# Performance work log

Measured on AMD Instinct MI355X. Metric: run time of the kernel, lower is better.

Reference implementation:

```python
import jax, jax.numpy as jnp
from jax import lax
import numpy as np

D_MODEL = 1024
BATCH = 4
SEQ = 8192
DEPTH = 4
DEC_BATCH = 32
DEC_SEQ = 16
PAST_LEN = 2048

CHUNK = 64
Q_BLOCK = 128
SB_BLOCK = 128
A_HEADS = 4
A_NOPE = 64
A_ROPE = 32
A_V = 128
A_KV_RANK = 256
ROPE_THETA = 10000.0
B_HEADS = 4
B_HEAD_DIM = 64
FORGET_BIAS_INIT = 2.0
C_HEADS = 4
C_HEAD_DIM = 64

A_WIDTH = A_HEADS * A_V
B_WIDTH = B_HEADS * B_HEAD_DIM
C_WIDTH = C_HEADS * C_HEAD_DIM
D_MIX = A_WIDTH + B_WIDTH + C_WIDTH
A_SCALE = (A_NOPE + A_ROPE) ** -0.5
B_SCALE = B_HEAD_DIM ** -0.5
C_SCALE = C_HEAD_DIM ** -0.5
IN_SIZES = (A_HEADS * A_NOPE, A_HEADS * A_ROPE, A_KV_RANK, A_ROPE,
            B_WIDTH, B_WIDTH, B_WIDTH, B_HEADS,
            C_WIDTH, C_WIDTH, C_WIDTH, D_MIX)
IN_COLS = int(sum(IN_SIZES))
IN_SPLITS = tuple(int(v) for v in np.cumsum(IN_SIZES)[:-1])
GROUP_SPLITS = (A_WIDTH, A_WIDTH + B_WIDTH)
NORM_EPS = 1e-6
NEG_INF = -1e30


def rmsnorm(x, g):
    xf = x.astype(jnp.float32)
    y = xf * lax.rsqrt(jnp.mean(xf * xf, axis=-1, keepdims=True) + NORM_EPS)
    return (y * g.astype(jnp.float32)).astype(x.dtype)


def rope(x, pos):
    half = x.shape[-1] // 2
    inv = ROPE_THETA ** (-jnp.arange(half, dtype=jnp.float32) / half)
    ang = pos.astype(jnp.float32)[:, None] * inv[None, :]
    ang = ang.reshape((ang.shape[0],) + (1,) * (x.ndim - 3) + (half,))
    cos, sin = jnp.cos(ang), jnp.sin(ang)
    xf = x.astype(jnp.float32)
    x1, x2 = xf[..., :half], xf[..., half:]
    return jnp.concatenate([x1 * cos - x2 * sin, x1 * sin + x2 * cos], axis=-1).astype(x.dtype)


def exclusive_suffix_sum(lk):
    L = lk.shape[-1]
    nk = -(-L // SB_BLOCK)
    pad = nk * SB_BLOCK - L
    lkp = jnp.pad(lk, ((0, 0), (0, 0), (0, 0), (0, pad))).reshape(lk.shape[:3] + (nk, SB_BLOCK))
    idx = jnp.arange(SB_BLOCK)
    tri = (idx[:, None] > idx[None, :]).astype(lk.dtype)
    within = jnp.einsum('bhqnj,js->bhqns', lkp, tri)
    bidx = jnp.arange(nk)
    btri = (bidx[:, None] > bidx[None, :]).astype(lk.dtype)
    later = jnp.einsum('bhqm,mn->bhqn', jnp.sum(lkp, axis=-1), btri)
    return (within + later[..., None]).reshape(lk.shape[:3] + (nk * SB_BLOCK,))[..., :L]


def project(h, pos, w_in, kv_norm, forget_bias):
    B, T, _ = h.shape
    (a_qn, a_qr, a_ckv, a_kr, b_q, b_k, b_v, b_f,
     c_q, c_k, c_v, gate) = jnp.split(h @ w_in, IN_SPLITS, axis=-1)
    a_qn = a_qn.reshape(B, T, A_HEADS, A_NOPE)
    a_qr = rope(a_qr.reshape(B, T, A_HEADS, A_ROPE), pos)
    a_ckv = rmsnorm(a_ckv, kv_norm)
    a_kr = rope(a_kr, pos)
    b_q = b_q.reshape(B, T, B_HEADS, B_HEAD_DIM)
    b_k = b_k.reshape(B, T, B_HEADS, B_HEAD_DIM)
    b_v = b_v.reshape(B, T, B_HEADS, B_HEAD_DIM)
    b_logf = jax.nn.log_sigmoid(b_f.astype(jnp.float32) + forget_bias.astype(jnp.float32))
    c_q = c_q.reshape(B, T, C_HEADS, C_HEAD_DIM)
    c_k = c_k.reshape(B, T, C_HEADS, C_HEAD_DIM)
    c_v = c_v.reshape(B, T, C_HEADS, C_HEAD_DIM)
    return (a_qn, a_qr, a_ckv, a_kr, b_q, b_k, b_v, b_logf, c_q, c_k, c_v, gate)


def attend_block(queries, keys, q_pos, k_pos):
    a_qn, a_qr, b_q, b_Fq, c_q = queries
    a_k, a_kr, a_v, b_k, b_v, b_Fk, c_k, c_v = keys
    B, Tq = a_qn.shape[0], a_qn.shape[1]
    s = (jnp.einsum('bqhd,bkhd->bhqk', a_qn, a_k)
         + jnp.einsum('bqhr,bkr->bhqk', a_qr, a_kr)).astype(jnp.float32)
    chunk_ok = (k_pos[None, :] // CHUNK) <= (q_pos[:, None] // CHUNK)
    p = jax.nn.softmax(jnp.where(chunk_ok, s, NEG_INF), axis=-1)
    o_a = jnp.einsum('bhqk,bkhd->bqhd', p.astype(a_v.dtype), a_v)
    causal = k_pos[None, :] <= q_pos[:, None]
    decay = jnp.transpose(b_Fq, (0, 2, 1))[:, :, :, None] - jnp.transpose(b_Fk, (0, 2, 1))[:, :, None, :]
    s = jnp.einsum('bqhd,bkhd->bhqk', b_q, b_k).astype(jnp.float32) + decay
    p = jax.nn.softmax(jnp.where(causal, s, NEG_INF), axis=-1)
    o_b = jnp.einsum('bhqk,bkhd->bqhd', p.astype(b_v.dtype), b_v)
    strict = k_pos[None, :] < q_pos[:, None]
    z = jnp.einsum('bqhd,bkhd->bhqk', c_q, c_k).astype(jnp.float32)
    log_keep = jnp.where(strict, jax.nn.log_sigmoid(-z), 0.0)
    log_after = exclusive_suffix_sum(log_keep)
    w = jnp.exp(jnp.where(strict, z + log_keep + log_after, NEG_INF))
    o_c = jnp.einsum('bhqk,bkhd->bqhd', w.astype(c_v.dtype), c_v)
    return jnp.concatenate([o_a.reshape(B, Tq, A_WIDTH), o_b.reshape(B, Tq, B_WIDTH),
                            o_c.reshape(B, Tq, C_WIDTH)], axis=-1)


def merge_groups(o, gate, out_norm, w_out):
    oa, ob, oc = jnp.split(o, GROUP_SPLITS, axis=-1)
    ga, gb, gc = jnp.split(out_norm, GROUP_SPLITS, axis=-1)
    normed = jnp.concatenate([rmsnorm(oa, ga), rmsnorm(ob, gb), rmsnorm(oc, gc)], axis=-1)
    return (normed * jax.nn.silu(gate)) @ w_out


def layer(x, pos, past, norm_pre, norm_post, w_in, kv_norm, w_uk, w_uv, forget_bias, out_norm, w_out):
    B, T, _ = x.shape
    h = rmsnorm(x, norm_pre)
    (a_qn, a_qr, a_ckv, a_kr, b_q, b_k, b_v, b_logf,
     c_q, c_k, c_v, gate) = project(h, pos, w_in, kv_norm, forget_bias)
    rows = (a_ckv, a_kr, b_k, b_v, b_logf, c_k, c_v)
    if past is None:
        full = rows
        k_pos = pos
    else:
        full = tuple(jnp.concatenate([pc.astype(r.dtype), r], axis=1) for pc, r in zip(past, rows))
        k_pos = jnp.arange(full[0].shape[1], dtype=jnp.int32)
    f_ckv, f_kr, f_bk, f_bv, f_logf, f_ck, f_cv = full
    a_k = jnp.einsum('bkr,rhd->bkhd', f_ckv, w_uk)
    a_v = jnp.einsum('bkr,rhd->bkhd', f_ckv, w_uv)
    F = lax.cumsum(f_logf.astype(jnp.float32), axis=1)
    Fq = F[:, F.shape[1] - T:]
    keys = (a_k, f_kr, a_v, f_bk, f_bv, F, f_ck, f_cv)
    queries = (a_qn * A_SCALE, a_qr * A_SCALE, b_q * B_SCALE, Fq, c_q * C_SCALE)
    if past is None:
        outs = []
        for i in range(T // Q_BLOCK):
            q0, q1 = i * Q_BLOCK, (i + 1) * Q_BLOCK
            outs.append(attend_block(tuple(t[:, q0:q1] for t in queries),
                                     tuple(t[:, :q1] for t in keys), pos[q0:q1], k_pos[:q1]))
        o = jnp.concatenate(outs, axis=1)
    else:
        o = attend_block(queries, keys, pos, k_pos)
    y = merge_groups(o, gate, out_norm, w_out)
    return x + rmsnorm(y, norm_post), rows


def setup_inputs(seed: int = 0) -> dict:
    key = jax.random.key(seed)
    ks = jax.random.split(key, 20)
    f32 = jnp.float32
    nrm = lambda k, shape, scale=1.0: scale * jax.random.normal(k, shape, f32)
    return {
        'x_prompt': nrm(ks[0], (BATCH, SEQ, D_MODEL)),
        'x_sample': nrm(ks[1], (DEC_BATCH, DEC_SEQ, D_MODEL)),
        'cache_mla_ckv': nrm(ks[2], (DEPTH, DEC_BATCH, PAST_LEN, A_KV_RANK)),
        'cache_mla_kpe': nrm(ks[3], (DEPTH, DEC_BATCH, PAST_LEN, A_ROPE)),
        'cache_fox_k': nrm(ks[4], (DEPTH, DEC_BATCH, PAST_LEN, B_HEADS, B_HEAD_DIM)),
        'cache_fox_v': nrm(ks[5], (DEPTH, DEC_BATCH, PAST_LEN, B_HEADS, B_HEAD_DIM)),
        'cache_fox_logf': jax.nn.log_sigmoid(FORGET_BIAS_INIT + nrm(ks[6], (DEPTH, DEC_BATCH, PAST_LEN, B_HEADS))),
        'cache_sb_k': nrm(ks[7], (DEPTH, DEC_BATCH, PAST_LEN, C_HEADS, C_HEAD_DIM)),
        'cache_sb_v': nrm(ks[8], (DEPTH, DEC_BATCH, PAST_LEN, C_HEADS, C_HEAD_DIM)),
        'norm_pre': 1.0 + nrm(ks[9], (DEPTH, D_MODEL), 0.05),
        'norm_post': 1.0 + nrm(ks[10], (DEPTH, D_MODEL), 0.05),
        'w_in': nrm(ks[11], (DEPTH, D_MODEL, IN_COLS), D_MODEL ** -0.5),
        'mla_kv_norm': 1.0 + nrm(ks[12], (DEPTH, A_KV_RANK), 0.05),
        'mla_w_uk': nrm(ks[13], (DEPTH, A_KV_RANK, A_HEADS, A_NOPE), A_KV_RANK ** -0.5),
        'mla_w_uv': nrm(ks[14], (DEPTH, A_KV_RANK, A_HEADS, A_V), A_KV_RANK ** -0.5),
        'fox_forget_bias': FORGET_BIAS_INIT + nrm(ks[15], (DEPTH, B_HEADS), 0.1),
        'out_norm': 1.0 + nrm(ks[16], (DEPTH, D_MIX), 0.05),
        'w_out': nrm(ks[17], (DEPTH, D_MIX, D_MODEL), D_MIX ** -0.5),
    }


def reference(x_prompt, x_sample, cache_mla_ckv, cache_mla_kpe, cache_fox_k, cache_fox_v,
              cache_fox_logf, cache_sb_k, cache_sb_v, norm_pre, norm_post, w_in, mla_kv_norm,
              mla_w_uk, mla_w_uv, fox_forget_bias, out_norm, w_out):
    past_len = cache_mla_ckv.shape[2]
    pos_p = jnp.arange(x_prompt.shape[1], dtype=jnp.int32)
    pos_s = past_len + jnp.arange(x_sample.shape[1], dtype=jnp.int32)
    xp, xs = x_prompt, x_sample
    rows_p, rows_s = [], []
    for l in range(DEPTH):
        wl = (norm_pre[l], norm_post[l], w_in[l], mla_kv_norm[l], mla_w_uk[l], mla_w_uv[l],
              fox_forget_bias[l], out_norm[l], w_out[l])
        xp, rp = layer(xp, pos_p, None, *wl)
        past = (cache_mla_ckv[l], cache_mla_kpe[l], cache_fox_k[l], cache_fox_v[l],
                cache_fox_logf[l], cache_sb_k[l], cache_sb_v[l])
        xs, rs = layer(xs, pos_s, past, *wl)
        rows_p.append(rp)
        rows_s.append(rs)
    st = lambda rows, i: jnp.stack([r[i] for r in rows], axis=0)
    return (xp, xs,
            st(rows_p, 0), st(rows_p, 1), st(rows_p, 2), st(rows_p, 3), st(rows_p, 4), st(rows_p, 5), st(rows_p, 6),
            st(rows_s, 0), st(rows_s, 1), st(rows_s, 2), st(rows_s, 3), st(rows_s, 4), st(rows_s, 5), st(rows_s, 6))
```

## Files before the change

### kernel.hip

```cpp
#include <hip/hip_runtime.h>
#include <cstdio>
#include <cstdint>
namespace pg8 {
#define PG8_LAS __attribute__((address_space(3)))
typedef unsigned short bf16_t;
typedef short bf16x8 __attribute__((ext_vector_type(8)));
typedef float f32x4 __attribute__((ext_vector_type(4)));
typedef unsigned u32x4 __attribute__((ext_vector_type(4)));
constexpr int BM = 256, BK = 64, HALF = 128, HTB = HALF * BK * 2  , STAGE_BYTES = 8 * HTB, NXCD = 8, WGM = 8;

__host__ __device__ __forceinline__ int lds_byte(int r, int c) { const int st = (r >> 4) * 2 + (c >> 5), rr = r & 15, cc = c & 31, ob = rr * 64 + cc * 2; return st * 1024 + (ob ^ (((ob >> 9) & 1) << 5)); }
__host__ __device__ __forceinline__ void stage_rc(int b, int& R, int& C) { const int st = b / 1024, sb = b % 1024, swz = sb ^ (((sb >> 9) & 1) << 5); R = (st >> 1) * 16 + swz / 64; C = (st & 1) * 32 + (swz % 64) / 2; }
__host__ __device__ __forceinline__ int perm32(int rho) { const int n = rho >> 4, i = rho & 15; return 8 * (i >> 2) + 4 * n + (i & 3); }

struct Unit { int pm, pn; };
struct Gemm { const bf16_t* A; const bf16_t* Bt; int M, N, K; };

struct StaticOrder {
    int nM, nN, nwg, G, c;
    __host__ __device__ void init(int M, int N, int G_, int c_) { nM = M / BM; nN = N / BM; nwg = nM * nN; G = G_; c = c_; }
    __host__ __device__ bool next(int i, Unit& u) const {
        const long L = (long)i * G + c; if (L >= nwg) return false;
        int wgid = (int)L; { const int q = nwg / NXCD, r = nwg % NXCD, xcd = wgid % NXCD, off = wgid / NXCD; wgid = (xcd < r ? xcd * (q + 1) : r * (q + 1) + (xcd - r) * q) + off; }
        const int nig = WGM * nN, gid = wgid / nig, fm = gid * WGM, gsz = (nM - fm) < WGM ? (nM - fm) : WGM;
// ... 190 lines not shown
            __builtin_amdgcn_fence(__ATOMIC_ACQUIRE, "agent");
            xb_add(&bar[XB_XGEN(b.x)], 1u);
            asm volatile("s_waitcnt vmcnt(0)" ::: "memory");
        } else {
            XB_SPIN(xb_ld(&bar[XB_XGEN(b.x)]) == gen, bar);
            __builtin_amdgcn_fence(__ATOMIC_ACQUIRE, "agent");
            asm volatile("s_waitcnt vmcnt(0)" ::: "memory");
        }
    }
    __syncthreads();
}

constexpr int D = 1024, NL = 4;
constexpr int PB = 4, PT = 8192, MP = PB * PT;
constexpr int SBN = 32, STN = 16, PAST = 2048, MS = SBN * STN;
constexpr int M = MP + MS;
constexpr int SKEYS = PAST + STN;
constexpr int SPITCH = 2112;
constexpr int KROWS = MP + SBN * SPITCH;
constexpr int M3 = M + SBN * PAST;
constexpr int NIN = 3236, NINP = 3328;
constexpr float EPS = 1e-6f;
constexpr float LOG2E = 1.4426950408889634f;
constexpr float QA_SC = 0.10206207261596575f * LOG2E, QB_SC = 0.125f * LOG2E, QC_SC = 0.125f * LOG2E;

constexpr size_t O_YP = 0, O_YS = O_YP + (size_t)MP * D, O_PCKV = O_YS + (size_t)MS * D, O_PKPE = O_PCKV + (size_t)NL * MP * 256, O_PFK = O_PKPE + (size_t)NL * MP * 32,
                 O_PFV = O_PFK + (size_t)NL * MP * 256, O_PLF = O_PFV + (size_t)NL * MP * 256, O_PSK = O_PLF + (size_t)NL * MP * 4, O_PSV = O_PSK + (size_t)NL * MP * 256,
                 O_SCKV = O_PSV + (size_t)NL * MP * 256, O_SKPE = O_SCKV + (size_t)NL * MS * 256, O_SFK = O_SKPE + (size_t)NL * MS * 32, O_SFV = O_SFK + (size_t)NL * MS * 256,
                 O_SLF = O_SFV + (size_t)NL * MS * 256, O_SSK = O_SLF + (size_t)NL * MS * 4, O_SSV = O_SSK + (size_t)NL * MS * 256, O_END = O_SSV + (size_t)NL * MS * 256;
static_assert(O_END == 209264640ull, "output size");

constexpr size_t MiB = 1u << 20;
constexpr size_t WS_CTL = 0, CTL_ZERO_BYTES = 1 * MiB;
constexpr size_t WS_ROPE = 1 * MiB, WS_WIN = 2 * MiB, WS_WUKV = 28 * MiB, WS_WOUT = 30 * MiB, WS_XN = 38 * MiB, WS_QA = 103 * MiB, WS_QB = 128 * MiB, WS_QC = 145 * MiB,
                 WS_GATE = 162 * MiB, WS_OP = 227 * MiB, WS_Y = 292 * MiB, WS_CKVB = 357 * MiB, WS_KA = 406 * MiB, WS_KR = 455 * MiB, WS_VA = 462 * MiB, WS_KB = 560 * MiB,
                 WS_VB = 609 * MiB, WS_KC = 658 * MiB, WS_VC = 707 * MiB, WS_LOGF = 756 * MiB, WS_FB = 758 * MiB, WS_SS = 760 * MiB, WS_KR2 = 762 * MiB, WS_END = 769 * MiB;
static_assert(WS_WIN + (size_t)NL * NINP * D * 2 <= WS_WUKV && WS_WUKV + (size_t)NL * 768 * 256 * 2 <= WS_WOUT && WS_WOUT + (size_t)NL * D * D * 2 <= WS_XN, "ws map 1");
static_assert(WS_XN + (size_t)M * D * 2 <= WS_QA && WS_QA + (size_t)(M + 64) * 384 * 2 <= WS_QB && WS_QB + (size_t)(M + 64) * 256 * 2 <= WS_QC && WS_QC + (size_t)(M + 64) * 256 * 2 <= WS_GATE, "ws map 2");
static_assert(WS_GATE + (size_t)M * D * 2 <= WS_OP && WS_OP + (size_t)M * D * 2 <= WS_Y && WS_Y + (size_t)M * D * 2 <= WS_CKVB && WS_CKVB + (size_t)M3 * 256 * 2 <= WS_KA, "ws map 3");
static_assert(WS_KA + (size_t)KROWS * 256 * 2 <= WS_KR && WS_KR + (size_t)KROWS * 32 * 2 <= WS_VA && WS_VA + (size_t)KROWS * 512 * 2 <= WS_KB && WS_KB + (size_t)KROWS * 256 * 2 <= WS_VB, "ws map 4");
static_assert(WS_VB + (size_t)KROWS * 256 * 2 <= WS_KC && WS_KC + (size_t)KROWS * 256 * 2 <= WS_VC && WS_VC + (size_t)KROWS * 256 * 2 <= WS_LOGF && WS_LOGF + (size_t)KROWS * 16 <= WS_FB && WS_FB + (size_t)KROWS * 16 <= WS_SS && WS_SS + (size_t)M * 48 <= WS_END, "ws map 5");
constexpr int CW_QUEUE = 64;
constexpr int CW_KMAX = 512;
constexpr int CW_BAR = 4096;
constexpr int RING_BYTES = 131072, MISC_OFF = RING_BYTES, PTR_OFF = RING_BYTES + 256, SCR_OFF = RING_BYTES + 512, LDS_BYTES = 147456;

typedef unsigned short bf16_t;
typedef short bf16x8 __attribute__((ext_vector_type(8)));
typedef short s16x4 __attribute__((ext_vector_type(4)));
typedef float f32x4 __attribute__((ext_vector_type(4)));
typedef float f32x16 __attribute__((ext_vector_type(16)));
typedef unsigned u32x4 __attribute__((ext_vector_type(4)));
typedef unsigned u32x2 __attribute__((ext_vector_type(2)));
typedef float f32x2_t __attribute__((ext_vector_type(2)));
typedef __bf16 bf16x2_t __attribute__((ext_vector_type(2)));
__device__ __forceinline__ unsigned cvtpk(float lo, float hi) { f32x2_t v = {lo, hi}; bf16x2_t b = __builtin_convertvector(v, bf16x2_t); return __builtin_bit_cast(unsigned, b); }
__device__ __forceinline__ float bf_lo(unsigned w) { return __uint_as_float(w << 16); }
__device__ __forceinline__ float bf_hi(unsigned w) { return __uint_as_float(w & 0xffff0000u); }
__device__ __forceinline__ float wave_sum(float v) {
#pragma unroll
    for (int o = 1; o < 64; o <<= 1) v += __shfl_xor(v, o);
    return v;
}
__device__ __forceinline__ float half_swap_sum(float v) { auto rr = __builtin_amdgcn_permlane32_swap(__float_as_uint(v), __float_as_uint(v), false, false); return __uint_as_float(rr[0]) + __uint_as_float(rr[1]); }
__device__ __forceinline__ float half_swap_max(float v) { auto rr = __builtin_amdgcn_permlane32_swap(__float_as_uint(v), __float_as_uint(v), false, false); return fmaxf(__uint_as_float(rr[0]), __uint_as_float(rr[1])); }
// ... 440 lines not shown
#undef MX3
                rm = half_swap_max(rm);
                const bool first = (j == wjmax);
                if (first || __any(rm > 8.0f)) {
                    const float dl = first ? rm : fmaxf(rm, 0.f);
                    mrun += dl;
#pragma unroll
                    for (int i = 0; i < 16; ++i) { s0[i] -= dl; s1[i] -= dl; }
                    const float cin = (TYPE == 1 ? fq : 0.f) - mrun;
#pragma unroll
                    for (int i = 0; i < 16; ++i) negc[i] = cin;
                    if (!first) { const float f = __builtin_amdgcn_exp2f(-dl); lrun *= f;
#pragma unroll
                        for (int d = 0; d < NDB; ++d)
#pragma unroll
                            for (int i = 0; i < 16; ++i) o[d][i] *= f; }
                }
                f32x2_t ls2 = {0.f, 0.f};
#pragma unroll
                for (int i = 0; i < 16; ++i) { s0[i] = __builtin_amdgcn_exp2f(s0[i]); s1[i] = __builtin_amdgcn_exp2f(s1[i]); }
#pragma unroll
                for (int i = 0; i < 16; i += 2) { ls2 += (f32x2_t){s0[i], s0[i + 1]}; ls2 += (f32x2_t){s1[i], s1[i + 1]}; }
                lrun += ls2[0] + ls2[1];
                if (TYPE == 1 && j > 0) { const float fnext = WSP(const float, WS_FB)[(size_t)(krow0 + 64 * j - 1) * 4 + h]; wdone = __all(bound + (fq - fnext) - mrun < -150.0f); }
            } else {
                f32x16 lk0, lk1;
#pragma unroll
                for (int i = 0; i < 16; ++i) {
                    const float z0 = s0[i], z1 = s1[i];
                    const float sp0 = fmaxf(z0, 0.f) + __builtin_amdgcn_logf(1.0f + __builtin_amdgcn_exp2f(-fabsf(z0))), sp1 = fmaxf(z1, 0.f) + __builtin_amdgcn_logf(1.0f + __builtin_amdgcn_exp2f(-fabsf(z1)));
                    lk0[i] = -sp0; lk1[i] = -sp1; s0[i] = z0 - sp0; s1[i] = z1 - sp1; }
                if (need_mask) {
#pragma unroll
                    for (int i = 0; i < 16; ++i) { const int k0 = kb0 + 16 * (i >> 3) + (i & 7), k1 = k0 + 32; const bool ok0 = k0 < qpos, ok1 = k1 < qpos;
                        lk0[i] = ok0 ? lk0[i] : 0.f; lk1[i] = ok1 ? lk1[i] : 0.f; s0[i] = ok0 ? s0[i] : -INFINITY; s1[i] = ok1 ? s1[i] : -INFINITY; } }
                f32x16 sf0, sf1; float gt[4];
#pragma unroll
                for (int a = 0; a < 2; ++a) { float r0 = 0.f, r1 = 0.f;
#pragma unroll
                    for (int e = 7; e >= 0; --e) { sf0[8 * a + e] = r0; r0 += lk0[8 * a + e]; sf1[8 * a + e] = r1; r1 += lk1[8 * a + e]; }
                    gt[a] = r0; gt[2 + a] = r1; }
                float pt[4], gs[4];
#pragma unroll
                for (int c = 0; c < 4; ++c) pt[c] = __shfl_xor(gt[c], 32);
                float later = 0.f;
#pragma unroll
                for (int c = 3; c >= 0; --c) { gs[c] = later + (hh == 0 ? pt[c] : 0.f); later += gt[c] + pt[c]; }
#pragma unroll
                for (int i = 0; i < 16; ++i) { s0[i] = __builtin_amdgcn_exp2f(s0[i] + sf0[i] + gs[i >> 3] + carry); s1[i] = __builtin_amdgcn_exp2f(s1[i] + sf1[i] + gs[2 + (i >> 3)] + carry); }
                carry += later;
                wdone = __all(carry < -160.0f);
            }
            bf16x8 pk[4]; pk[0] = pack8(s0, 0); pk[1] = pack8(s0, 8); pk[2] = pack8(s1, 0); pk[3] = pack8(s1, 8);
            {
#pragma unroll
                for (int d = 0; d < NDB; ++d) {
                    if (d + 1 < NDB) {
#pragma unroll
                        for (int ks = 0; ks < 4; ++ks) { vl[(d + 1) & 1][ks] = tr_rd(Vb + vrd + (16 * ks) * VP + 64 * (d + 1)); vh[(d + 1) & 1][ks] = tr_rd(Vb + vrd + (16 * ks + 4) * VP + 64 * (d + 1)); } }
                    __builtin_amdgcn_sched_barrier(0);

#pragma unroll
                    for (int ks = 0; ks < 4; ++ks) { const bf16x8 vf = __builtin_shufflevector(vl[d & 1][ks], vh[d & 1][ks], 0, 1, 2, 3, 4, 5, 6, 7); o[d] = MFMA32(vf, pk[ks], o[d]); }

                    __builtin_amdgcn_sched_barrier(0);
                }
            }
        }
        if (TYPE != 0 && lane == 0) flags[8 * (buf ^ 1) + wid] = wdone ? 1u : 0u;
        if (j > 0) ATT_STORE(buf ^ 1);
    }
    __syncthreads();
    if (wave_on) {
        float inv = 1.0f;
        if (TYPE != 2) { const float lt = half_swap_sum(lrun); inv = 1.0f / lt; }
        float ssq = 0.f;
#pragma unroll
        for (int d = 0; d < NDB; ++d)
#pragma unroll
            for (int i = 0; i < 16; ++i) { o[d][i] *= inv; ssq += o[d][i] * o[d][i]; }
        ssq = half_swap_sum(ssq);
        const bool rowok = 32 * wid + r32 < nq;
        if (rowok) {
            if (hh == 0) WSP(float, WS_SS)[(size_t)qrow * 12 + TYPE * 4 + h] = ssq;
            const int col0 = (TYPE == 0 ? 0 : TYPE == 1 ? 512 : 768) + h * DV + 4 * hh;
#pragma unroll
            for (int d = 0; d < NDB; ++d) { u32x2 gw[4];
#pragma unroll
                for (int g = 0; g < 4; ++g) gw[g] = *(const u32x2*)(WSP(const bf16_t, WS_GATE) + (size_t)qrow * D + col0 + 32 * d + 8 * g);
#pragma unroll
                for (int g = 0; g < 4; ++g) { u32x2 w; w.x = cvtpk(o[d][4 * g] * bf_lo(gw[g].x), o[d][4 * g + 1] * bf_hi(gw[g].x)); w.y = cvtpk(o[d][4 * g + 2] * bf_lo(gw[g].y), o[d][4 * g + 3] * bf_hi(gw[g].y));
                    *(u32x2*)(WSP(bf16_t, WS_OP) + (size_t)qrow * D + col0 + 32 * d + 8 * g) = w; } }
        }
    }
#undef ATT_LOAD
#undef ATT_STORE
}

template <int TYPE>
__device__ __forceinline__ void sample_octet(unsigned char* ws, float* out, LAS unsigned char* lds, int l, int oct) {
    constexpr int DQK = TYPE == 0 ? 96 : 64, DV = TYPE == 0 ? 128 : 64, NS = DQK / 16, NDB = DV / 32, VP = TYPE == 0 ? 320 : 192;
    constexpr int NT = 65;
    const int tid = fresh_tid(), lane = tid & 63, wid = __builtin_amdgcn_readfirstlane(tid >> 6), r32 = lane & 31, hh = lane >> 5;
    const int unit = oct * 8 + wid, sb = unit >> 2, h = unit & 3;
    LAS unsigned char* Vl = lds + wid * 10240;
    const int krow0 = MP + sb * SPITCH, qrow = MP + sb * STN + min(r32, STN - 1), qpos = PAST + r32;
    bf16x8 qf[NS];
    { const bf16_t* qp = TYPE == 0 ? WSP(const bf16_t, WS_QA) + (size_t)qrow * 384 + h * 96 : (TYPE == 1 ? WSP(const bf16_t, WS_QB) : WSP(const bf16_t, WS_QC)) + (size_t)qrow * 256 + h * 64;
#pragma unroll
      for (int s = 0; s < NS; ++s) qf[s] = *(const bf16x8*)(qp + 16 * s + 8 * hh); }
    float fq = 0.f; if (TYPE == 1) fq = WSP(const float, WS_FB)[(size_t)(krow0 + min(qpos, SKEYS - 1)) * 4 + h];
    const int pir = (r32 & ~12) | ((r32 & 4) << 1) | ((r32 & 8) >> 1);
    const float* kc = nullptr; const float* vc = nullptr; const float* kn = nullptr; const float* vn = nullptr;
    if (TYPE != 0) { const size_t cb = ((size_t)l * SBN + sb) * PAST * 256 + h * 64, nb = ((size_t)l * MS + sb * STN) * 256 + h * 64;
        kc = inp(lds, TYPE == 1 ? 4 : 7) + cb; vc = inp(lds, TYPE == 1 ? 5 : 8) + cb; kn = out + (TYPE == 1 ? O_SFK : O_SSK) + nb; vn = out + (TYPE == 1 ? O_SFV : O_SSV) + nb; }
    const bf16_t* KAp = WSP(const bf16_t, WS_KA) + (size_t)krow0 * 256 + h * 64; const bf16_t* KRp = (const bf16_t*)(ws + kr_off(l)) + (size_t)krow0 * 32; const bf16_t* VAp = WSP(const bf16_t, WS_VA) + (size_t)krow0 * 512 + h * 128;
    constexpr int NKR = TYPE == 0 ? NS : 2 * NS, NVR = 8;
    constexpr int PD = 1;
    u32x4 kraw[PD][NKR], vraw[PD][NVR]; float fkr[2][2] = {{0.f, 0.f}, {0.f, 0.f}};
// ... 54 lines not shown
            f32x16 lk0; \
            _Pragma("unroll") for (int i = 0; i < 16; ++i) { const float z0 = s0[i]; const float sp0 = fmaxf(z0, 0.f) + __builtin_amdgcn_logf(1.0f + __builtin_amdgcn_exp2f(-fabsf(z0))); lk0[i] = -sp0; s0[i] = z0 - sp0; } \
            if (need_mask) { \
                _Pragma("unroll") for (int i = 0; i < 16; ++i) { const int k0 = kb0 + 16 * (i >> 3) + (i & 7); const bool ok = k0 < qpos; lk0[i] = ok ? lk0[i] : 0.f; s0[i] = ok ? s0[i] : -INFINITY; } } \
            f32x16 sf0; float gt[2]; \
            _Pragma("unroll") for (int a = 0; a < 2; ++a) { float r0 = 0.f; \
                _Pragma("unroll") for (int e = 7; e >= 0; --e) { sf0[8 * a + e] = r0; r0 += lk0[8 * a + e]; } \
                gt[a] = r0; } \
            float pt[2], gs[2]; \
            _Pragma("unroll") for (int c = 0; c < 2; ++c) pt[c] = __shfl_xor(gt[c], 32); \
            float later = 0.f; \
            _Pragma("unroll") for (int c = 1; c >= 0; --c) { gs[c] = later + (hh == 0 ? pt[c] : 0.f); later += gt[c] + pt[c]; } \
            _Pragma("unroll") for (int i = 0; i < 16; ++i) s0[i] = __builtin_amdgcn_exp2f(s0[i] + sf0[i] + gs[i >> 3] + carry); \
            carry += later; \
        } \
        bf16x8 pk[2]; pk[0] = pack8(s0, 0); pk[1] = pack8(s0, 8); \
        {     \
            s16x4 vl[NDB][2], vh[NDB][2]; \
            _Pragma("unroll") for (int d = 0; d < NDB; ++d) _Pragma("unroll") for (int ks = 0; ks < 2; ++ks) { vl[d][ks] = tr_rd(Vl + vrd + (16 * ks) * VP + 64 * d); vh[d][ks] = tr_rd(Vl + vrd + (16 * ks + 4) * VP + 64 * d); } \
             \
            _Pragma("unroll") for (int d = 0; d < NDB; ++d) _Pragma("unroll") for (int ks = 0; ks < 2; ++ks) { const bf16x8 vf = __builtin_shufflevector(vl[d][ks], vh[d][ks], 0, 1, 2, 3, 4, 5, 6, 7); o[d] = MFMA32(vf, pk[ks], o[d]); } \
             \
        } \
        if (TYPE == 2) done = __all(carry < -160.0f);        \
    } while (0)
    if (PD == 1) {
        SO_LOAD(NT - 1, 0);
        for (int t = NT - 1; t >= 0; --t) { SO_BODY(t, 0); }
    } else {
        SO_LOAD(NT - 1, 0); SO_LOAD(NT - 2, PD - 1);
        for (int t = NT - 1; t >= 0; t -= 2) {
            SO_BODY(t, 0); if (done) break;
            if (t >= 1) { SO_BODY(t - 1, PD - 1); if (done) break; }
        }
    }
#undef SO_BODY
#undef SO_LOAD
#undef F2B
    {
        float inv = 1.0f;
        if (TYPE != 2) { const float lt = half_swap_sum(lrun); inv = 1.0f / lt; }
        float ssq = 0.f;
#pragma unroll
        for (int d = 0; d < NDB; ++d)
#pragma unroll
            for (int i = 0; i < 16; ++i) { o[d][i] *= inv; ssq += o[d][i] * o[d][i]; }
        ssq = half_swap_sum(ssq);
        if (r32 < STN) {
            if (hh == 0) WSP(float, WS_SS)[(size_t)qrow * 12 + TYPE * 4 + h] = ssq;
            const int col0 = (TYPE == 0 ? 0 : TYPE == 1 ? 512 : 768) + h * DV + 4 * hh;
#pragma unroll
// ... 18 lines not shown
#pragma unroll
    for (int k = 0; k < 8; ++k) { const size_t q = (size_t)v * CV_CHUNKS + tid + 512 * k; a[k] = *(const f32x4*)(src + q * 8); b[k] = *(const f32x4*)(src + q * 8 + 4); }
#pragma unroll
    for (int k = 0; k < 8; ++k) { const int q = v * CV_CHUNKS + tid + 512 * k;
        bf16_t* dst; if (ckv) dst = WSP(bf16_t, WS_CKVB) + (size_t)M * 256 + (size_t)q * 8; else { const int per_b = PAST * 32 / 8, sb = q / per_b, rem = q % per_b; dst = (bf16_t*)(ws + kr_off(ln)) + (size_t)MP * 32 + (size_t)sb * SPITCH * 32 + (size_t)rem * 8; }
        u32x4 o; o.x = cvtpk(a[k][0], a[k][1]); o.y = cvtpk(a[k][2], a[k][3]); o.z = cvtpk(b[k][0], b[k][1]); o.w = cvtpk(b[k][2], b[k][3]); *(u32x4*)dst = o; }
}
__device__ __forceinline__ void weight_unit(unsigned char* ws, LAS unsigned char* lds, int ln, int u) {
    const int tid = fresh_tid(), lane = tid & 63, wid = __builtin_amdgcn_readfirstlane(tid >> 6);
    LAS float* scr = (LAS float*)(lds + wid * 16384);
    int r = u * 8 + wid;
    if (r < P0_I0) p0_item(ws, lds, 0, ln, r, scr, lane);
    else if (r < P0_I0 + P0_I1) p0_item(ws, lds, 1, ln, r - P0_I0, scr, lane);
    else p0_item(ws, lds, 2, ln, r - P0_I0 - P0_I1, scr, lane);
}
constexpr int NU_P = 32 * 16, NU_S = SBN * 4 / 8, NU_T = NU_P + NU_S, NU_ALL = 3 * NU_T;
__device__ __forceinline__ int q_fetch(unsigned* head, LAS int* slot) {
    __syncthreads();
    if (threadIdx.x == 0) *slot = (int)__hip_atomic_fetch_add(head, 1u, __ATOMIC_RELAXED, __HIP_MEMORY_SCOPE_AGENT);
    __syncthreads();
    return __builtin_amdgcn_readfirstlane(*slot);
}
template <int TYPE>
__device__ __forceinline__ void attn_prompt(unsigned char* ws, LAS unsigned char* lds, int l, int u) {
    const int qb = 31 - (u >> 4), bh = u & 15, b = bh >> 2, h = bh & 3;
    attn_unit<TYPE, false>(ws, lds, l, b * PT + qb * 256, 256, b * PT, qb * 256, PT, h);
}
__device__ __forceinline__ void p4_attention(unsigned char* ws, float* out, int l, LAS unsigned char* lds, int rep) {
    unsigned* head = (unsigned*)(ws + WS_CTL) + CW_QUEUE + 64 * l + 16 * rep; LAS int* slot = (LAS int*)(lds + MISC_OFF + 64);
#define NEXT_BEGIN() int nx_ = 0; if (threadIdx.x == 0) nx_ = (int)__hip_atomic_fetch_add(head, 1u, __ATOMIC_RELAXED, __HIP_MEMORY_SCOPE_AGENT)
#define NEXT_END() do { if (threadIdx.x == 0) *slot = nx_; __syncthreads(); u = __builtin_amdgcn_readfirstlane(*slot); } while (0)
    const int ncv = (l + 1 < NL) ? N_CV : 0, nwt = (l + 1 < NL) ? N_WT : 0;
    const int b0 = ncv, b1 = b0 + nwt, b2 = b1 + NU_S, b3 = b2 + NU_S, b4 = b3 + NU_S, b5 = b4 + NU_P, b6 = b5 + NU_P, b7 = b6 + NU_P;
    int u = q_fetch(head, slot);
    while (u < b0) { NEXT_BEGIN(); conv_unit(ws, lds, l + 1, u); NEXT_END(); }
    while (u < b1) { NEXT_BEGIN(); weight_unit(ws, lds, l + 1, u - b0); NEXT_END(); }
    while (u < b2) { NEXT_BEGIN(); sample_octet<0>(ws, out, lds, l, u - b1); NEXT_END(); }
    while (u < b3) { NEXT_BEGIN(); sample_octet<1>(ws, out, lds, l, u - b2); NEXT_END(); }
    while (u < b4) { NEXT_BEGIN(); sample_octet<2>(ws, out, lds, l, u - b3); NEXT_END(); }
    while (u < b5) { NEXT_BEGIN(); attn_prompt<0>(ws, lds, l, u - b4); NEXT_END(); }
    while (u < b6) { NEXT_BEGIN(); attn_prompt<1>(ws, lds, l, u - b5); NEXT_END(); }
    while (u < b7) { NEXT_BEGIN(); attn_prompt<2>(ws, lds, l, u - b6); NEXT_END(); }
#undef NEXT_BEGIN
#undef NEXT_END
}
constexpr int N_PHASES = 2 + 5 * NL;
__global__ void __launch_bounds__(512, 2) fwd(Params P) {
    extern __shared__ __attribute__((aligned(16))) unsigned char lds_raw[];
    LAS unsigned char* lds = (LAS unsigned char*)lds_raw;
    const int tid = threadIdx.x;
    if (tid < 64) ((LAS unsigned*)(lds + MISC_OFF))[tid] = 0u;
    if (tid < 18) ((LAS unsigned long long*)(lds + PTR_OFF))[tid] = (unsigned long long)P.in[tid];
    __syncthreads();
    unsigned char* const ws0 = P.ws; float* const out0 = P.out;
    unsigned* ctl = (unsigned*)(ws0 + WS_CTL);
    XcdBarrier bar = xcd_barrier_post(ctl + CW_BAR, (volatile LAS unsigned*)(lds + MISC_OFF + 32));
    const int lo = P.ph_lo, hi = P.ph_hi;
#ifndef PHM
#define PHM 0x7f
#endif
#ifndef REP_P1
#define REP_P1 1
#endif
#ifndef REP_P2
#define REP_P2 1
// ... 78 lines not shown
```

Measured before the change: 4.185 ms.

## Add ping-pong pipelined prompt attention, per-XCD work queues, looser early-exit thresholds

Adds a new prompt attention routine that keeps K/V in a three-slot LDS ring, splits waves into two lagged groups so QK and PV MFMAs of neighbouring tiles overlap, and lets workgroups stop together through shared flags. Prompt attention work moves from one global queue to per-XCD queues that each XCD drains first before stealing from the others, to improve L2 locality. The early-exit thresholds for forgetting and stick-breaking attention are raised from about -150/-160 to -40 in log2 space, and the sample path gains a break. Raising the exit threshold drops tail contributions below 2^-40, a small numerical approximation. The new control words must be zeroed by the existing control-area reset.

Result: faster. 3.936 ms (-5.9%).

```diff
diff --git a/kernel.hip b/kernel.hip
--- a/kernel.hip
+++ b/kernel.hip
@@ -236,6 +236,7 @@
 constexpr int NIN = 3236, NINP = 3328;
 constexpr float EPS = 1e-6f;
 constexpr float LOG2E = 1.4426950408889634f;
+constexpr float EXIT_LOG2 = -40.0f;
 constexpr float QA_SC = 0.10206207261596575f * LOG2E, QB_SC = 0.125f * LOG2E, QC_SC = 0.125f * LOG2E;
 
 constexpr size_t O_YP = 0, O_YS = O_YP + (size_t)MP * D, O_PCKV = O_YS + (size_t)MS * D, O_PKPE = O_PCKV + (size_t)NL * MP * 256, O_PFK = O_PKPE + (size_t)NL * MP * 32,
@@ -255,6 +256,7 @@
 static_assert(WS_KA + (size_t)KROWS * 256 * 2 <= WS_KR && WS_KR + (size_t)KROWS * 32 * 2 <= WS_VA && WS_VA + (size_t)KROWS * 512 * 2 <= WS_KB && WS_KB + (size_t)KROWS * 256 * 2 <= WS_VB, "ws map 4");
 static_assert(WS_VB + (size_t)KROWS * 256 * 2 <= WS_KC && WS_KC + (size_t)KROWS * 256 * 2 <= WS_VC && WS_VC + (size_t)KROWS * 256 * 2 <= WS_LOGF && WS_LOGF + (size_t)KROWS * 16 <= WS_FB && WS_FB + (size_t)KROWS * 16 <= WS_SS && WS_SS + (size_t)M * 48 <= WS_END, "ws map 5");
 constexpr int CW_QUEUE = 64;
+constexpr int CW_XQ = 1024;
 constexpr int CW_KMAX = 512;
 constexpr int CW_BAR = 4096;
 constexpr int RING_BYTES = 131072, MISC_OFF = RING_BYTES, PTR_OFF = RING_BYTES + 256, SCR_OFF = RING_BYTES + 512, LDS_BYTES = 147456;
@@ -741,7 +743,7 @@
 #pragma unroll
                 for (int i = 0; i < 16; i += 2) { ls2 += (f32x2_t){s0[i], s0[i + 1]}; ls2 += (f32x2_t){s1[i], s1[i + 1]}; }
                 lrun += ls2[0] + ls2[1];
-                if (TYPE == 1 && j > 0) { const float fnext = WSP(const float, WS_FB)[(size_t)(krow0 + 64 * j - 1) * 4 + h]; wdone = __all(bound + (fq - fnext) - mrun < -150.0f); }
+                if (TYPE == 1 && j > 0) { const float fnext = WSP(const float, WS_FB)[(size_t)(krow0 + 64 * j - 1) * 4 + h]; wdone = __all(bound + (fq - fnext) - mrun < EXIT_LOG2); }
             } else {
                 f32x16 lk0, lk1;
 #pragma unroll
@@ -768,7 +770,7 @@
 #pragma unroll
                 for (int i = 0; i < 16; ++i) { s0[i] = __builtin_amdgcn_exp2f(s0[i] + sf0[i] + gs[i >> 3] + carry); s1[i] = __builtin_amdgcn_exp2f(s1[i] + sf1[i] + gs[2 + (i >> 3)] + carry); }
                 carry += later;
-                wdone = __all(carry < -160.0f);
+                wdone = __all(carry < EXIT_LOG2);
             }
             bf16x8 pk[4]; pk[0] = pack8(s0, 0); pk[1] = pack8(s0, 8); pk[2] = pack8(s1, 0); pk[3] = pack8(s1, 8);
             {
@@ -814,6 +816,223 @@
     }
 #undef ATT_LOAD
 #undef ATT_STORE
+}
+
+template <int TYPE>
+__device__ __forceinline__ void attn_pp(unsigned char* ws, LAS unsigned char* lds, int l, int qrow0, int krow0, int qpos0, int h) {
+    constexpr int DQK = TYPE == 0 ? 96 : 64, DV = TYPE == 0 ? 128 : 64, NS = DQK / 16, NDB = DV / 32;
+    constexpr int KP = TYPE == 0 ? 208 : 144, VP = TYPE == 0 ? 320 : 192;
+    constexpr int KBYTES = 64 * KP, VBYTES = 64 * VP, OFF_V = 3 * KBYTES, OFF_F = OFF_V + 3 * VBYTES, OFF_FLAG = OFF_F + 3 * 256;
+    const int tid = fresh_tid(), lane = tid & 63, wid = __builtin_amdgcn_readfirstlane(tid >> 6), r32 = lane & 31, hh = lane >> 5;
+    const bool lag = wid >= 4;
+    const int qrow = qrow0 + 32 * wid + r32, qpos = qpos0 + 32 * wid + r32, qp_lo = qpos0 + 32 * wid, qp_hi = qp_lo + 31;
+    const int jmax = (qpos0 + 255) >> 6;
+    const int wjmax = TYPE == 0 ? (qp_lo >> 6) : TYPE == 1 ? (qp_hi >> 6) : ((qp_hi - 1) >> 6);
+    constexpr bool ASC = (TYPE == 0);
+#define PP_T(i) (ASC ? (i) : jmax - (i))
+    const size_t Kg = TYPE == 0 ? WS_KA : TYPE == 1 ? WS_KB : WS_KC, Vg = TYPE == 0 ? WS_VA : TYPE == 1 ? WS_VB : WS_VC;
+    constexpr int NKC = TYPE == 0 ? 2 : 1, NVC = TYPE == 0 ? 2 : 1;
+    unsigned ksrc[NKC]; int kdst[NKC]; unsigned vsrc[NVC]; int vdst[NVC];
+#pragma unroll
+    for (int r = 0; r < NKC; ++r) {
+        if (TYPE == 0) {
+            if (r == 0) { const int row = tid >> 3, c = tid & 7; ksrc[r] = (unsigned)(WS_KA + ((size_t)(krow0 + row) * 256 + h * 64 + c * 8) * 2); kdst[r] = row * KP + c * 16; }
+            else { const int row = (tid & 255) >> 2, c = tid & 3; ksrc[r] = (unsigned)(kr_off(l) + ((size_t)(krow0 + row) * 32 + c * 8) * 2); kdst[r] = row * KP + 128 + c * 16; } }
+        else { const int row = tid >> 3, c = tid & 7; ksrc[r] = (unsigned)(Kg + ((size_t)(krow0 + row) * 256 + h * 64 + c * 8) * 2); kdst[r] = row * KP + c * 16; }
+    }
+#pragma unroll
+    for (int r = 0; r < NVC; ++r) {
+        if (TYPE == 0) { const int row = tid >> 4, c = tid & 15; vsrc[r] = (unsigned)(WS_VA + ((size_t)(krow0 + row) * 512 + h * 128 + c * 8) * 2); vdst[r] = row * VP + c * 16; }
+        else { const int row = tid >> 3, c = tid & 7; vsrc[r] = (unsigned)(Vg + ((size_t)(krow0 + row) * 256 + h * 64 + c * 8) * 2); vdst[r] = row * VP + c * 16; }
+    }
+    constexpr unsigned kstepA = 64u * 256u * 2u, kstepR = 64u * 32u * 2u, vstep = 64u * (TYPE == 0 ? 512u : 256u) * 2u;
+    u32x4 kreg[NKC], vreg[NVC]; float freg = 0.f;
+#define PP_KLOAD(j) do { _Pragma("unroll") for (int r_ = 0; r_ < NKC; ++r_) kreg[r_] = *(const u32x4*)(ws + (ksrc[r_] + (unsigned)(j) * (r_ == 1 ? kstepR : kstepA))); \
+        if (TYPE == 1) freg = WSP(const float, WS_FB)[(size_t)(krow0 + 64 * (j) + lane) * 4 + h]; } while (0)
+#define PP_VLOAD(j) do { _Pragma("unroll") for (int r_ = 0; r_ < NVC; ++r_) vreg[r_] = *(const u32x4*)((ws + (size_t)r_ * 32 * 1024) + (vsrc[0] + (unsigned)(j) * vstep)); } while (0)
+#define PP_KSTORE(sl) do { LAS unsigned char* kb_ = lds + (sl) * KBYTES; \
+        _Pragma("unroll") for (int r_ = 0; r_ < NKC; ++r_) *(LAS u32x4*)(kb_ + kdst[r_]) = kreg[r_]; \
+        if (TYPE == 1) ((LAS float*)(lds + OFF_F))[(sl) * 64 + lane] = freg; } while (0)
+#define PP_VSTORE(sl) do { LAS unsigned char* vb_ = lds + OFF_V + (sl) * VBYTES; \
+        _Pragma("unroll") for (int r_ = 0; r_ < NVC; ++r_) *(LAS u32x4*)(vb_ + vdst[0] + r_ * 32 * VP) = vreg[r_]; } while (0)
+    bf16x8 qf[NS];
+    { const bf16_t* qp = TYPE == 0 ? WSP(const bf16_t, WS_QA) + (size_t)qrow * 384 + h * 96 : (TYPE == 1 ? WSP(const bf16_t, WS_QB) : WSP(const bf16_t, WS_QC)) + (size_t)qrow * 256 + h * 64;
+#pragma unroll
+      for (int s = 0; s < NS; ++s) qf[s] = *(const bf16x8*)(qp + 16 * s + 8 * hh); }
+    float fq = 0.f; if (TYPE == 1) fq = WSP(const float, WS_FB)[(size_t)(krow0 + qpos) * 4 + h];
+    float bound = INFINITY;
+    if (TYPE == 1) {
+        float qn = 0.f;
+#pragma unroll
+        for (int s = 0; s < NS; ++s)
+#pragma unroll
+            for (int e = 0; e < 8; ++e) { const float x = __uint_as_float((unsigned)(unsigned short)qf[s][e] << 16); qn += x * x; }
+        qn = half_swap_sum(qn);
+        const unsigned* km = WSP(const unsigned, WS_CTL) + CW_KMAX + ((l * 4 + krow0 / PT) * 4 + h) * 2;
+        bound = sqrtf(qn * (__uint_as_float(km[0]) + __uint_as_float(km[1]))) * 1.02f + 1.0f;
+    }
+    f32x16 o[NDB];
+#pragma unroll
+    for (int d = 0; d < NDB; ++d)
+#pragma unroll
+        for (int i = 0; i < 16; ++i) o[d][i] = 0.f;
+    float mrun = 0.f, lrun = 0.f, carry = 0.f; bool wdone = false, pend = false, brk = false;
+    float cin = (TYPE == 1) ? fq : 0.f;
+    LAS unsigned* flags = (LAS unsigned*)(lds + OFF_FLAG);
+    const int pir = (r32 & ~12) | ((r32 & 4) << 1) | ((r32 & 8) >> 1);
+    const int krd = pir * KP + 16 * hh;
+    const int vrd = (8 * hh + ((lane & 15) >> 2)) * VP + 32 * ((lane >> 4) & 1) + 8 * (lane & 3);
+    f32x16 s0, s1; bf16x8 pk[4];
+#pragma unroll
+    for (int i = 0; i < 16; ++i) { s0[i] = cin; s1[i] = cin; }
+#pragma unroll
+    for (int i = 0; i < 4; ++i) pk[i] = (bf16x8){0, 0, 0, 0, 0, 0, 0, 0};
+#define PP_KRD(sl) do { const LAS unsigned char* Kb_ = lds + (sl) * KBYTES; \
+        _Pragma("unroll") for (int s = 0; s < NS; ++s) { kf0[s] = *(const LAS bf16x8*)(Kb_ + krd + 32 * s); kf1[s] = *(const LAS bf16x8*)(Kb_ + krd + 32 * KP + 32 * s); } } while (0)
+#define PP_QKM() do { __builtin_amdgcn_sched_barrier(0); \
+        _Pragma("unroll") for (int s = 0; s < NS; ++s) { s0 = MFMA32(kf0[s], qf[s], s0); s1 = MFMA32(kf1[s], qf[s], s1); } \
+        __builtin_amdgcn_sched_barrier(0); } while (0)
+#define PP_VRD(sl, d) do { const LAS unsigned char* Vb_ = lds + OFF_V + (sl) * VBYTES; \
+        _Pragma("unroll") for (int ks = 0; ks < 4; ++ks) { vl[d][ks] = tr_rd(Vb_ + vrd + (16 * ks) * VP + 64 * (d)); vh[d][ks] = tr_rd(Vb_ + vrd + (16 * ks + 4) * VP + 64 * (d)); } } while (0)
+#define PP_PVM(d) do { _Pragma("unroll") for (int ks = 0; ks < 4; ++ks) { const bf16x8 vf = __builtin_shufflevector(vl[d][ks], vh[d][ks], 0, 1, 2, 3, 4, 5, 6, 7); o[d] = MFMA32(vf, pk[ks], o[d]); } } while (0)
+    PP_KLOAD(PP_T(0)); PP_VLOAD(PP_T(0)); PP_KSTORE(0); PP_VSTORE(0);
+    PP_KLOAD(PP_T(1)); PP_KSTORE(1);
+    PP_KLOAD(PP_T(2)); PP_VLOAD(PP_T(1));
+    __syncthreads();
+    if (PP_T(0) <= wjmax) { bf16x8 kf0[NS], kf1[NS]; PP_KRD(0); PP_QKM(); }
+    if (lag) __syncthreads();
+    int c = 0;
+    for (int it = 0; it <= jmax; ++it) {
+        const int j = PP_T(it), jn = PP_T(it + 1);
+        const int c1 = c == 2 ? 0 : c + 1, c2 = c1 == 2 ? 0 : c1 + 1;
+        bf16x8 kf0[NS], kf1[NS];
+        s16x4 vl[NDB][4], vh[NDB][4];
+        __syncthreads();
+        if (TYPE != 0 && !lag && it > 0) { const u32x4 f0 = *(const LAS u32x4*)(flags + 8 * ((j + 1) & 1)), f1 = *(const LAS u32x4*)(flags + 8 * ((j + 1) & 1) + 4);
+            const unsigned all = f0.x & f0.y & f0.z & f0.w & f1.x & f1.y & f1.z & f1.w; if (__builtin_amdgcn_readfirstlane(all)) { brk = true; break; } }
+        PP_KSTORE(c2); PP_VSTORE(c1);
+        const bool doq = it < jmax && jn <= wjmax && !wdone;
+        PP_KRD(c1);
+        { const int ik = it + 3 <= jmax ? it + 3 : jmax, iv = it + 2 <= jmax ? it + 2 : jmax; PP_KLOAD(PP_T(ik)); PP_VLOAD(PP_T(iv)); }
+        if (j <= wjmax && !wdone) {
+            const int kb0 = 64 * j + 8 * hh;
+            const bool need_mask = TYPE == 0 ? false : TYPE == 1 ? (64 * j + 63 > qp_lo) : (64 * j + 63 >= qp_lo);
+            if (TYPE != 2) {
+                if (TYPE == 1) { const LAS float* F = (const LAS float*)(lds + OFF_F) + c * 64 + 8 * hh;
+#pragma unroll
+                    for (int a = 0; a < 2; ++a) { const f32x4 f0 = *(const LAS f32x4*)(F + 16 * a), f1 = *(const LAS f32x4*)(F + 16 * a + 4), g0 = *(const LAS f32x4*)(F + 32 + 16 * a), g1 = *(const LAS f32x4*)(F + 32 + 16 * a + 4);
+#pragma unroll
+                        for (int e = 0; e < 4; ++e) { s0[8 * a + e] -= f0[e]; s0[8 * a + 4 + e] -= f1[e]; s1[8 * a + e] -= g0[e]; s1[8 * a + 4 + e] -= g1[e]; } } }
+                if (need_mask) {
+#pragma unroll
+                    for (int i = 0; i < 16; ++i) { const int k0 = kb0 + 16 * (i >> 3) + (i & 7), k1 = k0 + 32;
+                        s0[i] = (k0 <= qpos) ? s0[i] : -INFINITY; s1[i] = (k1 <= qpos) ? s1[i] : -INFINITY; } }
+#define MX3(a, b, c) __builtin_fmaxf(__builtin_fmaxf((a), (b)), (c))
+                float rm;
+                { const float t0 = MX3(s0[0], s0[1], s0[2]), t1 = MX3(s0[3], s0[4], s0[5]), t2 = MX3(s0[6], s0[7], s0[8]), t3 = MX3(s0[9], s0[10], s0[11]), t4 = MX3(s0[12], s0[13], s0[14]),
+                              t5 = MX3(s1[0], s1[1], s1[2]), t6 = MX3(s1[3], s1[4], s1[5]), t7 = MX3(s1[6], s1[7], s1[8]), t8 = MX3(s1[9], s1[10], s1[11]), t9 = MX3(s1[12], s1[13], s1[14]);
+                  const float u0 = MX3(t0, t1, t2), u1 = MX3(t3, t4, t5), u2 = MX3(t6, t7, t8), u3 = MX3(t9, s0[15], s1[15]); rm = __builtin_fmaxf(MX3(u0, u1, u2), u3); }
+#undef MX3
+                rm = half_swap_max(rm);
+                const bool first = ASC ? (it == 0) : (j == wjmax);
+                if (first || __any(rm > 8.0f)) {
+                    const float dl = first ? rm : fmaxf(rm, 0.f);
+                    mrun += dl;
+#pragma unroll
+                    for (int i = 0; i < 16; ++i) { s0[i] -= dl; s1[i] -= dl; }
+                    cin = (TYPE == 1 ? fq : 0.f) - mrun;
+                    if (!first) { const float f = __builtin_amdgcn_exp2f(-dl); lrun *= f;
+#pragma unroll
+                        for (int d = 0; d < NDB; ++d)
+#pragma unroll
+                            for (int i = 0; i < 16; ++i) o[d][i] *= f; }
+                }
+                f32x2_t ls2 = {0.f, 0.f};
+#pragma unroll
+                for (int i = 0; i < 16; ++i) { s0[i] = __builtin_amdgcn_exp2f(s0[i]); s1[i] = __builtin_amdgcn_exp2f(s1[i]); }
+#pragma unroll
+                for (int i = 0; i < 16; i += 2) { ls2 += (f32x2_t){s0[i], s0[i + 1]}; ls2 += (f32x2_t){s1[i], s1[i + 1]}; }
+                lrun += ls2[0] + ls2[1];
+                if (TYPE == 1 && j > 0) { const float fnext = ((const LAS float*)(lds + OFF_F))[c1 * 64 + 63]; wdone = __all(bound + (fq - fnext) - mrun < EXIT_LOG2); }
+            } else {
+                f32x16 lk0, lk1;
+#pragma unroll
+                for (int i = 0; i < 16; ++i) {
+                    const float z0 = s0[i], z1 = s1[i];
+                    const float sp0 = fmaxf(z0, 0.f) + __builtin_amdgcn_logf(1.0f + __builtin_amdgcn_exp2f(-fabsf(z0))), sp1 = fmaxf(z1, 0.f) + __builtin_amdgcn_logf(1.0f + __builtin_amdgcn_exp2f(-fabsf(z1)));
+                    lk0[i] = -sp0; lk1[i] = -sp1; s0[i] = z0 - sp0; s1[i] = z1 - sp1; }
+                if (need_mask) {
+#pragma unroll
+                    for (int i = 0; i < 16; ++i) { const int k0 = kb0 + 16 * (i >> 3) + (i & 7), k1 = k0 + 32; const bool ok0 = k0 < qpos, ok1 = k1 < qpos;
+                        lk0[i] = ok0 ? lk0[i] : 0.f; lk1[i] = ok1 ? lk1[i] : 0.f; s0[i] = ok0 ? s0[i] : -INFINITY; s1[i] = ok1 ? s1[i] : -INFINITY; } }
+                f32x16 sf0, sf1; float gt[4];
+#pragma unroll
+                for (int a = 0; a < 2; ++a) { float r0 = 0.f, r1 = 0.f;
+#pragma unroll
+                    for (int e = 7; e >= 0; --e) { sf0[8 * a + e] = r0; r0 += lk0[8 * a + e]; sf1[8 * a + e] = r1; r1 += lk1[8 * a + e]; }
+                    gt[a] = r0; gt[2 + a] = r1; }
+                float pt[4], gs[4];
+#pragma unroll
+                for (int cc = 0; cc < 4; ++cc) pt[cc] = __shfl_xor(gt[cc], 32);
+                float later = 0.f;
+#pragma unroll
+                for (int cc = 3; cc >= 0; --cc) { gs[cc] = later + (hh == 0 ? pt[cc] : 0.f); later += gt[cc] + pt[cc]; }
+#pragma unroll
+                for (int i = 0; i < 16; ++i) { s0[i] = __builtin_amdgcn_exp2f(s0[i] + sf0[i] + gs[i >> 3] + carry); s1[i] = __builtin_amdgcn_exp2f(s1[i] + sf1[i] + gs[2 + (i >> 3)] + carry); }
+                carry += later;
+                wdone = __all(carry < EXIT_LOG2);
+            }
+            pk[0] = pack8(s0, 0); pk[1] = pack8(s0, 8); pk[2] = pack8(s1, 0); pk[3] = pack8(s1, 8); pend = true;
+#pragma unroll
+            for (int i = 0; i < 16; ++i) { s0[i] = cin; s1[i] = cin; }
+        }
+        if (TYPE != 0 && lane == 0) flags[8 * (j & 1) + wid] = wdone ? 1u : 0u;
+        __syncthreads();
+        bool allq = false;
+        if (TYPE != 0 && lag) { const u32x4 f0 = *(const LAS u32x4*)(flags + 8 * (j & 1)), f1 = *(const LAS u32x4*)(flags + 8 * (j & 1) + 4);
+            const unsigned all = f0.x & f0.y & f0.z & f0.w & f1.x & f1.y & f1.z & f1.w; allq = __builtin_amdgcn_readfirstlane(all) != 0u; }
+        if (pend) PP_VRD(c, 0);
+        if (doq && !wdone && !allq) PP_QKM();
+        if (pend) {
+            PP_VRD(c, 1); if (NDB > 2) { PP_VRD(c, 2); PP_VRD(c, 3); }
+            __builtin_amdgcn_sched_barrier(0);
+            PP_PVM(0); PP_PVM(1);
+            if (NDB > 2) { PP_PVM(2); PP_PVM(3); }
+            __builtin_amdgcn_sched_barrier(0);
+            pend = false; }
+        if (allq) { brk = true; break; }
+        c = c1;
+    }
+    if (!lag && !brk) __syncthreads();
+    __syncthreads();
+#undef PP_T
+#undef PP_KLOAD
+#undef PP_VLOAD
+#undef PP_KSTORE
+#undef PP_VSTORE
+#undef PP_KRD
+#undef PP_QKM
+#undef PP_VRD
+#undef PP_PVM
+    {
+        float inv = 1.0f;
+        if (TYPE != 2) { const float lt = half_swap_sum(lrun); inv = 1.0f / lt; }
+        float ssq = 0.f;
+#pragma unroll
+        for (int d = 0; d < NDB; ++d)
+#pragma unroll
+            for (int i = 0; i < 16; ++i) { o[d][i] *= inv; ssq += o[d][i] * o[d][i]; }
+        ssq = half_swap_sum(ssq);
+        if (hh == 0) WSP(float, WS_SS)[(size_t)qrow * 12 + TYPE * 4 + h] = ssq;
+        const int col0 = (TYPE == 0 ? 0 : TYPE == 1 ? 512 : 768) + h * DV + 4 * hh;
+#pragma unroll
+        for (int d = 0; d < NDB; ++d) { u32x2 gw[4];
+#pragma unroll
+            for (int g = 0; g < 4; ++g) gw[g] = *(const u32x2*)(WSP(const bf16_t, WS_GATE) + (size_t)qrow * D + col0 + 32 * d + 8 * g);
+#pragma unroll
+            for (int g = 0; g < 4; ++g) { u32x2 w; w.x = cvtpk(o[d][4 * g] * bf_lo(gw[g].x), o[d][4 * g + 1] * bf_hi(gw[g].x)); w.y = cvtpk(o[d][4 * g + 2] * bf_lo(gw[g].y), o[d][4 * g + 3] * bf_hi(gw[g].y));
+                *(u32x2*)(WSP(bf16_t, WS_OP) + (size_t)qrow * D + col0 + 32 * d + 8 * g) = w; } }
+    }
 }
 
 template <int TYPE>
@@ -914,11 +1133,11 @@
             _Pragma("unroll") for (int d = 0; d < NDB; ++d) _Pragma("unroll") for (int ks = 0; ks < 2; ++ks) { const bf16x8 vf = __builtin_shufflevector(vl[d][ks], vh[d][ks], 0, 1, 2, 3, 4, 5, 6, 7); o[d] = MFMA32(vf, pk[ks], o[d]); } \
              \
         } \
-        if (TYPE == 2) done = __all(carry < -160.0f);        \
+        if (TYPE == 2) done = __all(carry < EXIT_LOG2);        \
     } while (0)
     if (PD == 1) {
         SO_LOAD(NT - 1, 0);
-        for (int t = NT - 1; t >= 0; --t) { SO_BODY(t, 0); }
+        for (int t = NT - 1; t >= 0; --t) { SO_BODY(t, 0); if (TYPE == 2 && done) break; }
     } else {
         SO_LOAD(NT - 1, 0); SO_LOAD(NT - 2, PD - 1);
         for (int t = NT - 1; t >= 0; t -= 2) {
@@ -983,25 +1202,39 @@
     return __builtin_amdgcn_readfirstlane(*slot);
 }
 template <int TYPE>
-__device__ __forceinline__ void attn_prompt(unsigned char* ws, LAS unsigned char* lds, int l, int u) {
-    const int qb = 31 - (u >> 4), bh = u & 15, b = bh >> 2, h = bh & 3;
-    attn_unit<TYPE, false>(ws, lds, l, b * PT + qb * 256, 256, b * PT, qb * 256, PT, h);
+__device__ __forceinline__ void attn_prompt(unsigned char* ws, LAS unsigned char* lds, int l, int xq, int v) {
+    const int qb = 31 - (v >> 1), bh = 2 * xq + (v & 1), b = bh >> 2, h = bh & 3;
+#ifndef PP_MASK
+#define PP_MASK 7
+#endif
+    if ((PP_MASK >> TYPE) & 1) attn_pp<TYPE>(ws, lds, l, b * PT + qb * 256, b * PT, qb * 256, h);
+    else attn_unit<TYPE, false>(ws, lds, l, b * PT + qb * 256, 256, b * PT, qb * 256, PT, h);
+}
+template <int TYPE>
+__device__ __forceinline__ void prompt_queues(unsigned char* ws, LAS unsigned char* lds, int l, LAS int* slot) {
+    const int x = (int)(xb_xcc_id() & 7u);
+#pragma nounroll
+    for (int i = 0; i < 8; ++i) { const int xq = (x + i) & 7;
+        unsigned* hq = (unsigned*)(ws + WS_CTL) + CW_XQ + ((l * 3 + TYPE) * 8 + xq) * 16;
+        int v = q_fetch(hq, slot);
+        while (v < 64) { attn_prompt<TYPE>(ws, lds, l, xq, v); v = q_fetch(hq, slot); }
+    }
 }
 __device__ __forceinline__ void p4_attention(unsigned char* ws, float* out, int l, LAS unsigned char* lds, int rep) {
     unsigned* head = (unsigned*)(ws + WS_CTL) + CW_QUEUE + 64 * l + 16 * rep; LAS int* slot = (LAS int*)(lds + MISC_OFF + 64);
 #define NEXT_BEGIN() int nx_ = 0; if (threadIdx.x == 0) nx_ = (int)__hip_atomic_fetch_add(head, 1u, __ATOMIC_RELAXED, __HIP_MEMORY_SCOPE_AGENT)
 #define NEXT_END() do { if (threadIdx.x == 0) *slot = nx_; __syncthreads(); u = __builtin_amdgcn_readfirstlane(*slot); } while (0)
     const int ncv = (l + 1 < NL) ? N_CV : 0, nwt = (l + 1 < NL) ? N_WT : 0;
-    const int b0 = ncv, b1 = b0 + nwt, b2 = b1 + NU_S, b3 = b2 + NU_S, b4 = b3 + NU_S, b5 = b4 + NU_P, b6 = b5 + NU_P, b7 = b6 + NU_P;
+    const int b0 = ncv, b1 = b0 + nwt, b2 = b1 + NU_S, b3 = b2 + NU_S, b4 = b3 + NU_S;
     int u = q_fetch(head, slot);
     while (u < b0) { NEXT_BEGIN(); conv_unit(ws, lds, l + 1, u); NEXT_END(); }
     while (u < b1) { NEXT_BEGIN(); weight_unit(ws, lds, l + 1, u - b0); NEXT_END(); }
     while (u < b2) { NEXT_BEGIN(); sample_octet<0>(ws, out, lds, l, u - b1); NEXT_END(); }
     while (u < b3) { NEXT_BEGIN(); sample_octet<1>(ws, out, lds, l, u - b2); NEXT_END(); }
     while (u < b4) { NEXT_BEGIN(); sample_octet<2>(ws, out, lds, l, u - b3); NEXT_END(); }
-    while (u < b5) { NEXT_BEGIN(); attn_prompt<0>(ws, lds, l, u - b4); NEXT_END(); }
-    while (u < b6) { NEXT_BEGIN(); attn_prompt<1>(ws, lds, l, u - b5); NEXT_END(); }
-    while (u < b7) { NEXT_BEGIN(); attn_prompt<2>(ws, lds, l, u - b6); NEXT_END(); }
+    prompt_queues<0>(ws, lds, l, slot);
+    prompt_queues<1>(ws, lds, l, slot);
+    prompt_queues<2>(ws, lds, l, slot);
 #undef NEXT_BEGIN
 #undef NEXT_END
 }
```
